# Performance work log

Measured on AMD Instinct MI355X. Metric: run time of the kernel, lower is better.

## Reference

```python
import math
import jax, jax.numpy as jnp
from jax import lax


D_MODEL = 1024
BATCH = 4
SEQ = 8192
DEPTH = 2

HEAD_DIM = 64
SB_HEADS = 8
SB_WIDTH = SB_HEADS * HEAD_DIM
SB_BLOCK = 128
MOBA_HEADS = 8
MOBA_WIDTH = MOBA_HEADS * HEAD_DIM
MOBA_BLOCK = 256
MOBA_TOPK = 3
MOBA_Q_CHUNK = 32
SWA_HEADS = 8
SWA_KV_HEADS = 2
SWA_GROUP = SWA_HEADS // SWA_KV_HEADS
SWA_WIDTH = SWA_HEADS * HEAD_DIM
SWA_KV_WIDTH = SWA_KV_HEADS * HEAD_DIM
SWA_WINDOW = 128
REL_BUCKETS = 32
REL_MAX_DIST = 128
REL_HEADS = MOBA_HEADS + SWA_HEADS
RMS_EPS = 1e-6

SPLIT_SIZES = (SB_WIDTH, SB_WIDTH, SB_WIDTH, SB_WIDTH,
               MOBA_WIDTH, MOBA_WIDTH, MOBA_WIDTH, MOBA_WIDTH,
               SWA_WIDTH, SWA_KV_WIDTH, SWA_KV_WIDTH, SWA_WIDTH,
               D_MODEL, D_MODEL, D_MODEL)
D_IN = sum(SPLIT_SIZES)


def rms_norm(x, w):
    xf = x.astype(jnp.float32)
    y = xf * lax.rsqrt(jnp.mean(xf * xf, axis=-1, keepdims=True) + RMS_EPS)
    return (y * w.astype(jnp.float32)).astype(x.dtype)


def _split_columns(u):
    parts, off = [], 0
    for n in SPLIT_SIZES:
        parts.append(u[..., off:off + n])
        off += n
    return parts


def _rel_bucket(dist):
    max_exact = REL_BUCKETS // 2
    n = jnp.maximum(dist, 0)
    nf = jnp.maximum(n, 1).astype(jnp.float32)
    large = max_exact + (jnp.log(nf / max_exact) / math.log(REL_MAX_DIST / max_exact)
                         * (REL_BUCKETS - max_exact)).astype(jnp.int32)
    large = jnp.minimum(large, REL_BUCKETS - 1)
    return jnp.where(n < max_exact, n, large)


def stick_breaking_attention(q, k, v):
    B, H, S, dh = q.shape
    nq = S // SB_BLOCK
    scale = dh ** -0.5
    qb = q.reshape(B, H, nq, SB_BLOCK, dh).transpose(2, 0, 1, 3, 4)
    kpos = jnp.arange(S)

    def block(args):
        qi, i = args
        qpos = i * SB_BLOCK + jnp.arange(SB_BLOCK)
        z = jnp.einsum('bhqd,bhkd->bhqk', qi, k).astype(jnp.float32) * scale
        past = kpos[None, :] < qpos[:, None]
        log_1m = jnp.where(past, jax.nn.log_sigmoid(-z), 0.0)
        between = lax.cumsum(log_1m, axis=3, reverse=True) - log_1m
        w = jnp.where(past, jnp.exp(jax.nn.log_sigmoid(z) + between), 0.0)
        return jnp.einsum('bhqk,bhkd->bhqd', w.astype(v.dtype), v)

    out = lax.map(block, (qb, jnp.arange(nq)))
    return out.transpose(1, 2, 0, 3, 4).reshape(B, H, S, dh)


def moba_attention(q, k, v, rel_table):
    B, H, S, dh = q.shape
    scale = dh ** -0.5
    nb = -(-S // MOBA_BLOCK)
    pad = nb * MOBA_BLOCK - S
    padding = ((0, 0), (0, 0), (0, pad), (0, 0))
    kb = jnp.pad(k, padding).reshape(B, H, nb, MOBA_BLOCK, dh)
    vb = jnp.pad(v, padding).reshape(B, H, nb, MOBA_BLOCK, dh)
    kmean = kb.astype(jnp.float32).mean(axis=3).astype(k.dtype)

    pos = jnp.arange(S)
    own = pos // MOBA_BLOCK
    gate = jnp.einsum('bhsd,bhnd->bhsn', q, kmean).astype(jnp.float32)
    past_blk = jnp.arange(nb)[None, :] < own[:, None]
    gate = jnp.where(past_blk, gate, -jnp.inf)
    k_sel = min(MOBA_TOPK, nb)
    _, idx = lax.top_k(gate, k_sel)
    valid = idx < own[:, None]

    nc = S // MOBA_Q_CHUNK
    C = MOBA_Q_CHUNK
    qc = q.reshape(B, H, nc, C, dh).transpose(2, 0, 1, 3, 4)
    idxc = idx.reshape(B, H, nc, C, k_sel).transpose(2, 0, 1, 3, 4)
    validc = valid.reshape(B, H, nc, C, k_sel).transpose(2, 0, 1, 3, 4)
    table = rel_table.T
    bi = jnp.arange(B)[:, None, None, None]
    hi = jnp.arange(H)[None, :, None, None]
    offs = jnp.arange(MOBA_BLOCK)
    n_sel = k_sel * MOBA_BLOCK

    def chunk(args):
        qi, ii, vi, c = args
        start = c * C
        qpos = start + jnp.arange(C)
        ob = start // MOBA_BLOCK
        ks = kb[bi, hi, ii].reshape(B, H, C, n_sel, dh)
        vs = vb[bi, hi, ii].reshape(B, H, C, n_sel, dh)
        kpos_sel = (ii[..., None] * MOBA_BLOCK + offs).reshape(B, H, C, n_sel)
        s_sel = jnp.einsum('bhqd,bhqkd->bhqk', qi, ks).astype(jnp.float32) * scale
        s_sel = s_sel + table[hi, _rel_bucket(qpos[:, None] - kpos_sel)]
        s_sel = jnp.where(jnp.repeat(vi, MOBA_BLOCK, axis=-1), s_sel, -jnp.inf)
        ko = lax.dynamic_index_in_dim(kb, ob, axis=2, keepdims=False)
        vo = lax.dynamic_index_in_dim(vb, ob, axis=2, keepdims=False)
        d_own = qpos[:, None] - (ob * MOBA_BLOCK + offs)[None, :]
        s_own = jnp.einsum('bhqd,bhkd->bhqk', qi, ko).astype(jnp.float32) * scale
        s_own = jnp.where(d_own >= 0, s_own + table[:, _rel_bucket(d_own)], -jnp.inf)
        p = jax.nn.softmax(jnp.concatenate([s_sel, s_own], axis=-1), axis=-1).astype(v.dtype)
        return (jnp.einsum('bhqk,bhqkd->bhqd', p[..., :n_sel], vs)
                + jnp.einsum('bhqk,bhkd->bhqd', p[..., n_sel:], vo))

    out = lax.map(chunk, (qc, idxc, validc, jnp.arange(nc)))
    return out.transpose(1, 2, 0, 3, 4).reshape(B, H, S, dh)


def swa_attention(q, k, v, sinks, rel_table):
    B, S, Hq, dh = q.shape
    W = SWA_WINDOW
    nb = S // W
    scale = dh ** -0.5
    qb = q.reshape(B, nb, W, SWA_KV_HEADS, SWA_GROUP, dh)
    kb = k.reshape(B, nb, W, SWA_KV_HEADS, dh)
    vb = v.reshape(B, nb, W, SWA_KV_HEADS, dh)
    prev = ((0, 0), (1, 0), (0, 0), (0, 0), (0, 0))
    kw = jnp.concatenate([jnp.pad(kb, prev)[:, :-1], kb], axis=2)
    vw = jnp.concatenate([jnp.pad(vb, prev)[:, :-1], vb], axis=2)
    s = jnp.einsum('bnqhgd,bnchd->bnhgqc', qb, kw).astype(jnp.float32) * scale
    ci = jnp.arange(2 * W)[None, :]
    dist = jnp.arange(W)[:, None] + W - ci
    bias = rel_table[_rel_bucket(dist)].astype(jnp.float32)
    bias = bias.transpose(2, 0, 1).reshape(SWA_KV_HEADS, SWA_GROUP, W, 2 * W)
    in_band = (dist >= 0) & (dist < W)
    key_exists = (jnp.arange(nb)[:, None] * W - W + ci) >= 0
    mask = in_band[None] & key_exists[:, None, :]
    s = jnp.where(mask[None, :, None, None], s + bias, -jnp.inf)
    sink = sinks.astype(jnp.float32).reshape(SWA_KV_HEADS, SWA_GROUP)[None, None, :, :, None, None]
    m = jnp.maximum(s.max(axis=-1, keepdims=True), sink)
    e = jnp.exp(s - m)
    p = (e / (e.sum(axis=-1, keepdims=True) + jnp.exp(sink - m))).astype(v.dtype)
    out = jnp.einsum('bnhgqc,bnchd->bnqhgd', p, vw)
    return out.reshape(B, S, Hq, dh)


def hybrid_layer(x, norm_w, w_in, w_proj_a, w_proj_b, w_proj_c, w_out, sinks, rel_bias):
    B, S, _ = x.shape
    h = rms_norm(x, norm_w)
    u = jnp.einsum('bsd,de->bse', h, w_in)
    (qa, ka, va, ga, qb, kb, vb, gb, qc, kc, vc, gc, ma, mb, mc) = _split_columns(u)

    def bhsd(t, n):
        return t.reshape(B, S, n, HEAD_DIM).transpose(0, 2, 1, 3)

    ya = stick_breaking_attention(bhsd(qa, SB_HEADS), bhsd(ka, SB_HEADS), bhsd(va, SB_HEADS))
    ya = ya.transpose(0, 2, 1, 3).reshape(B, S, SB_WIDTH)
    yb = moba_attention(bhsd(qb, MOBA_HEADS), bhsd(kb, MOBA_HEADS), bhsd(vb, MOBA_HEADS),
                        rel_bias[:, :MOBA_HEADS])
    yb = yb.transpose(0, 2, 1, 3).reshape(B, S, MOBA_WIDTH)
    yc = swa_attention(qc.reshape(B, S, SWA_HEADS, HEAD_DIM),
                       kc.reshape(B, S, SWA_KV_HEADS, HEAD_DIM),
                       vc.reshape(B, S, SWA_KV_HEADS, HEAD_DIM),
                       sinks, rel_bias[:, MOBA_HEADS:])
    yc = yc.reshape(B, S, SWA_WIDTH)

    ya = jnp.einsum('bse,ed->bsd', ya * jax.nn.silu(ga), w_proj_a)
    yb = jnp.einsum('bse,ed->bsd', yb * jax.nn.silu(gb), w_proj_b)
    yc = jnp.einsum('bse,ed->bsd', yc * jax.nn.silu(gc), w_proj_c)
    merged = jax.nn.sigmoid(ma) * ya + jax.nn.sigmoid(mb) * yb + jax.nn.sigmoid(mc) * yc
    return x + jnp.einsum('bsd,de->bse', merged, w_out)


def setup_inputs(seed: int = 0) -> dict:
    key = jax.random.key(seed)
    ks = jax.random.split(key, 10)
    f32 = jnp.float32
    x = jax.random.normal(ks[0], (BATCH, SEQ, D_MODEL), f32)
    norm_w = 1.0 + 0.02 * jax.random.normal(ks[1], (DEPTH, D_MODEL), f32)
    w_in = jax.random.normal(ks[2], (DEPTH, D_MODEL, D_IN), f32) * D_MODEL ** -0.5
    w_proj_a = jax.random.normal(ks[3], (DEPTH, SB_WIDTH, D_MODEL), f32) * SB_WIDTH ** -0.5
    w_proj_b = jax.random.normal(ks[4], (DEPTH, MOBA_WIDTH, D_MODEL), f32) * MOBA_WIDTH ** -0.5
    w_proj_c = jax.random.normal(ks[5], (DEPTH, SWA_WIDTH, D_MODEL), f32) * SWA_WIDTH ** -0.5
    w_out = jax.random.normal(ks[6], (DEPTH, D_MODEL, D_MODEL), f32) * D_MODEL ** -0.5
    sinks = 0.5 * jax.random.normal(ks[7], (DEPTH, SWA_HEADS), f32)
    rel_bias = 0.5 * jax.random.normal(ks[8], (REL_BUCKETS, REL_HEADS), f32)
    final_norm_w = 1.0 + 0.02 * jax.random.normal(ks[9], (D_MODEL,), f32)
    return {"x": x, "norm_w": norm_w, "w_in": w_in, "w_proj_a": w_proj_a,
            "w_proj_b": w_proj_b, "w_proj_c": w_proj_c, "w_out": w_out,
            "sinks": sinks, "rel_bias": rel_bias, "final_norm_w": final_norm_w}


def reference(x, norm_w, w_in, w_proj_a, w_proj_b, w_proj_c, w_out, sinks, rel_bias, final_norm_w):
    for layer in range(DEPTH):
        x = hybrid_layer(x, norm_w[layer], w_in[layer], w_proj_a[layer], w_proj_b[layer],
                         w_proj_c[layer], w_out[layer], sinks[layer], rel_bias)
    return rms_norm(x, final_norm_w)
```

## Files before the change

### kernel.hip

```cpp
#include <hip/hip_runtime.h>
#include <hip/hip_cooperative_groups.h>
#include <cstdio>
#include <cstdint>
namespace cg = cooperative_groups;

#define LAS __attribute__((address_space(3)))
#define DI __device__ __forceinline__
typedef unsigned short bf16_t;
typedef short bf16x8 __attribute__((ext_vector_type(8)));
typedef short s16x4 __attribute__((ext_vector_type(4)));
typedef float f32x4 __attribute__((ext_vector_type(4)));
typedef float f32x16 __attribute__((ext_vector_type(16)));
typedef unsigned u32x4 __attribute__((ext_vector_type(4)));
typedef unsigned u32x2 __attribute__((ext_vector_type(2)));

constexpr int BATCH = 4, SEQ = 8192, DM = 1024, T = BATCH * SEQ, DEPTH = 2;
constexpr int DIN = 8448, NU = 5376, PITCH = 6400, XB_COL = 5376;
constexpr int C_QA = 0, C_KA = 512, C_VA = 1024, C_GA = 1536, C_QB = 2048, C_KB = 2560, C_VB = 3072, C_GB = 3584, C_QC = 4096, C_KC = 4608, C_VC = 4736, C_GC = 4864;
constexpr int C_MERGED = 512;
constexpr int C_GS = 2560;
constexpr float LOG2E = 1.4426950408889634f;
constexpr float QSCALE = 0.125f * LOG2E;
constexpr float RMS_EPS = 1e-6f;
constexpr float NEG_INF = -__builtin_huge_valf();
// ... 243 lines not shown
#pragma unroll
        for (int m = 0; m < 4; ++m) { const f32x4 q = part[ai][m]; float t = (q.x + q.y) + (q.z + q.w); t += __shfl_xor(t, 16); t += __shfl_xor(t, 32);
            rs[ai][m] = 1.0f / sqrtf(t * (1.0f / DM) + RMS_EPS); }
}
struct EpiIn {
    bf16_t* act; const float* ssq; float* kpart; bool use_rs;
    DI void operator()(f32x4 (&acc)[2][2][4][2], const pg8::GUnit& u, int wr, int wc, int fr, int fq) const {
        const int row0 = u.pm * 256 + wr * 64 + fr; const int col0 = u.pn * 256 + wc * 32 + 8 * fq;
        const bool isq = (u.pn < 2) || (u.pn == 8) || (u.pn == 9) || (u.pn == 16) || (u.pn == 17);
        const float sc = isq ? QSCALE : 1.0f;
        const bool iskb = (u.pn == 10) || (u.pn == 11);
        float rs8[2][4];
        if (use_rs) rows_rstd8(rs8, ssq, row0, fq);
        else {
#pragma unroll
            for (int ai = 0; ai < 2; ++ai)
#pragma unroll
                for (int m = 0; m < 4; ++m) rs8[ai][m] = 1.0f;
        }
        f32x4 cs[2][2];
#pragma unroll
        for (int bj = 0; bj < 2; ++bj)
#pragma unroll
            for (int n = 0; n < 2; ++n) cs[bj][n] = (f32x4){0.f, 0.f, 0.f, 0.f};
#pragma unroll
        for (int ai = 0; ai < 2; ++ai)
#pragma unroll
            for (int m = 0; m < 4; ++m) {
                const int row = row0 + ai * 128 + m * 16;
                const float rs = rs8[ai][m] * sc;
                bf16_t* rowp = act + (size_t)row * PITCH + col0;
#pragma unroll
                for (int bj = 0; bj < 2; ++bj) {
                    const f32x4 v0 = acc[ai][bj][m][0] * rs, v1 = acc[ai][bj][m][1] * rs;
                    cs[bj][0] += v0; cs[bj][1] += v1;
                    u32x4 w; w.x = cvtpk(v0[0], v0[1]); w.y = cvtpk(v0[2], v0[3]); w.z = cvtpk(v1[0], v1[1]); w.w = cvtpk(v1[2], v1[3]);
                    *(u32x4*)(rowp + bj * 128) = w;
                }
            }
        if (iskb) {
#pragma unroll
            for (int bj = 0; bj < 2; ++bj)
#pragma unroll
                for (int n = 0; n < 2; ++n)
#pragma unroll
                    for (int j = 0; j < 4; ++j) { float v = cs[bj][n][j]; v += __shfl_xor(v, 1); v += __shfl_xor(v, 2); v += __shfl_xor(v, 4); v += __shfl_xor(v, 8); cs[bj][n][j] = v; }
            if (fr == 0) {
                float* kp = kpart + ((size_t)u.pm * 2 + wr) * 512 + (u.pn - 10) * 256 + wc * 32 + 8 * fq;
#pragma unroll
                for (int bj = 0; bj < 2; ++bj) { *(f32x4*)(kp + bj * 128) = cs[bj][0]; *(f32x4*)(kp + bj * 128 + 4) = cs[bj][1]; }
            }
        }
    }
};
struct EpiMerge {
    bf16_t* act; const float* ssq; bool use_rs;
    DI void operator()(f32x4 (&acc)[2][2][4][2], const pg8::GUnit& u, int wr, int wc, int fr, int fq) const {
        const int row0 = u.pm * 256 + wr * 64 + fr; const int col0 = u.pn * 256 + wc * 32 + 8 * fq;
        const int z = u.z;
        if ((z & 1) == 0) {
            float rs8[2][4];
            if (use_rs) rows_rstd8(rs8, ssq, row0, fq);
            else {
#pragma unroll
                for (int ai = 0; ai < 2; ++ai)
#pragma unroll
                    for (int m = 0; m < 4; ++m) rs8[ai][m] = 1.0f;
            }
#pragma unroll
            for (int ai = 0; ai < 2; ++ai)
#pragma unroll
                for (int m = 0; m < 4; ++m) {
                    bf16_t* gp = act + (size_t)(row0 + ai * 128 + m * 16) * PITCH + C_GS + col0;
                    const float rs = rs8[ai][m];
#pragma unroll
                    for (int bj = 0; bj < 2; ++bj) {
                        const f32x4 v0 = acc[ai][bj][m][0] * rs, v1 = acc[ai][bj][m][1] * rs;
                        u32x4 w; w.x = cvtpk(sigmoidf_(v0[0]), sigmoidf_(v0[1])); w.y = cvtpk(sigmoidf_(v0[2]), sigmoidf_(v0[3]));
                        w.z = cvtpk(sigmoidf_(v1[0]), sigmoidf_(v1[1])); w.w = cvtpk(sigmoidf_(v1[2]), sigmoidf_(v1[3]));
                        *(u32x4*)(gp + bj * 128) = w;
                    }
                }
        } else {
#pragma unroll
            for (int ai = 0; ai < 2; ++ai) {
                u32x4 gq[4][2], mq[4][2];
#pragma unroll
                for (int m = 0; m < 4; ++m) { const bf16_t* rp = act + (size_t)(row0 + ai * 128 + m * 16) * PITCH + col0;
#pragma unroll
                    for (int bj = 0; bj < 2; ++bj) { gq[m][bj] = *(const u32x4*)(rp + C_GS + bj * 128); if (z > 1) mq[m][bj] = *(const u32x4*)(rp + C_MERGED + bj * 128); } }
#pragma unroll
                for (int m = 0; m < 4; ++m) { bf16_t* mp = act + (size_t)(row0 + ai * 128 + m * 16) * PITCH + C_MERGED + col0;
#pragma unroll
                    for (int bj = 0; bj < 2; ++bj) {
                        const u32x4 g = gq[m][bj];
                        const f32x4 a0 = acc[ai][bj][m][0], a1 = acc[ai][bj][m][1];
                        float r0 = bflo(g.x) * a0[0], r1 = bfhi(g.x) * a0[1], r2 = bflo(g.y) * a0[2], r3 = bfhi(g.y) * a0[3];
                        float r4 = bflo(g.z) * a1[0], r5 = bfhi(g.z) * a1[1], r6 = bflo(g.w) * a1[2], r7 = bfhi(g.w) * a1[3];
                        if (z > 1) { const u32x4 pm_ = mq[m][bj];
                            r0 += bflo(pm_.x); r1 += bfhi(pm_.x); r2 += bflo(pm_.y); r3 += bfhi(pm_.y); r4 += bflo(pm_.z); r5 += bfhi(pm_.z); r6 += bflo(pm_.w); r7 += bfhi(pm_.w); }
                        u32x4 w; w.x = cvtpk(r0, r1); w.y = cvtpk(r2, r3); w.z = cvtpk(r4, r5); w.w = cvtpk(r6, r7);
                        *(u32x4*)(mp + bj * 128) = w;
                    } }
            }
        }
    }
};
struct EpiOut {
    const float* resid; float* out; bf16_t* act; float* ssq; bool last;
    DI void operator()(f32x4 (&acc)[2][2][4][2], const pg8::GUnit& u, int wr, int wc, int fr, int fq) const {
        const int row0 = u.pm * 256 + wr * 64 + fr; const int col0 = u.pn * 256 + wc * 32 + 8 * fq;
#pragma unroll
        for (int ai = 0; ai < 2; ++ai)
#pragma unroll
            for (int m = 0; m < 4; ++m) {
                const int row = row0 + ai * 128 + m * 16;
                const size_t off = (size_t)row * DM + col0;
                float q = 0.f;
#pragma unroll
                for (int bj = 0; bj < 2; ++bj) {
                    const f32x4 b0 = *(const f32x4*)(resid + off + bj * 128), b1 = *(const f32x4*)(resid + off + bj * 128 + 4);
                    const f32x4 v0 = b0 + acc[ai][bj][m][0], v1 = b1 + acc[ai][bj][m][1];
                    *(f32x4*)(out + off + bj * 128) = v0; *(f32x4*)(out + off + bj * 128 + 4) = v1;
                    q += (v0[0] * v0[0] + v0[1] * v0[1]) + (v0[2] * v0[2] + v0[3] * v0[3]) + (v1[0] * v1[0] + v1[1] * v1[1]) + (v1[2] * v1[2] + v1[3] * v1[3]);
                    if (!last) { u32x4 w; w.x = cvtpk(v0[0], v0[1]); w.y = cvtpk(v0[2], v0[3]); w.z = cvtpk(v1[0], v1[1]); w.w = cvtpk(v1[2], v1[3]);
                        *(u32x4*)(act + (size_t)row * PITCH + XB_COL + col0 + bj * 128) = w; }
                }
                q += __shfl_xor(q, 16); q += __shfl_xor(q, 32);
                if (fq == 0) ssq[(size_t)row * 16 + u.pn * 4 + wc] = q;
            }
    }
};

struct TrItem { const float* W; bf16_t* WT; const float* ks; int N, ldwt, item; };
DI void tr_load(f32x4 (&v)[8], float (&sc)[8], const TrItem& t, int lane) {
    const int nblk = t.N / 32, kb = t.item / nblk, nb = t.item % nblk, k0 = 64 * kb, n0 = 32 * nb;
#pragma unroll
    for (int i = 0; i < 8; ++i) { const int kk = 8 * i + (lane >> 3), nn = (lane & 7) * 4; v[i] = *(const f32x4*)(t.W + (size_t)(k0 + kk) * t.N + n0 + nn); sc[i] = t.ks ? t.ks[k0 + kk] : 1.0f; }
}
DI void tr_finish(const f32x4 (&v)[8], const float (&sc)[8], const TrItem& t, LAS float* scr, int lane) {
    const int nblk = t.N / 32, kb = t.item / nblk, nb = t.item % nblk, k0 = 64 * kb, n0 = 32 * nb;
#pragma unroll
    for (int i = 0; i < 8; ++i) { const int kk = 8 * i + (lane >> 3), nn = (lane & 7) * 4; const f32x4 w = v[i] * sc[i];
        LAS float* d = scr + kk * 33 + nn; d[0] = w.x; d[1] = w.y; d[2] = w.z; d[3] = w.w; }
    asm volatile("s_waitcnt lgkmcnt(0)" ::: "memory");
    const int c = lane & 7;
#pragma unroll
    for (int j = 0; j < 4; ++j) { const int n = (lane >> 3) + 8 * j; const LAS float* s = scr + (8 * c) * 33 + n;
        u32x4 o; o.x = cvtpk(s[0 * 33], s[1 * 33]); o.y = cvtpk(s[2 * 33], s[3 * 33]); o.z = cvtpk(s[4 * 33], s[5 * 33]); o.w = cvtpk(s[6 * 33], s[7 * 33]);
        *(u32x4*)(t.WT + (size_t)(n0 + n) * t.ldwt + k0 + 8 * c) = o; }
    asm volatile("s_waitcnt lgkmcnt(0)" ::: "memory");
}

#define MFMA32(a, b, c) __builtin_amdgcn_mfma_f32_32x32x16_bf16((a), (b), (c), 0, 0, 0)
typedef short v4i16_t __attribute__((ext_vector_type(4)));
DI s16x4 vtr(LAS const unsigned char* p) { return __builtin_bit_cast(s16x4, __builtin_amdgcn_ds_read_tr16_b64_v4i16((LAS v4i16_t*)p)); }
DI bf16x8 pack8(const f32x16& x, const int s) {
    u32x4 p; p.x = cvtpk(x[8 * s], x[8 * s + 1]); p.y = cvtpk(x[8 * s + 2], x[8 * s + 3]); p.z = cvtpk(x[8 * s + 4], x[8 * s + 5]); p.w = cvtpk(x[8 * s + 6], x[8 * s + 7]);
    return __builtin_bit_cast(bf16x8, p);
}
DI void qk_tile(f32x16& p0, f32x16& p1, LAS const unsigned char* Ks, const bf16x8 (&qf)[4], int r, int h) {
#pragma unroll
    for (int s = 0; s < 4; ++s) {
        const bf16x8 k0 = *(LAS const bf16x8*)(Ks + (2 * s + h) * 1024 + r * 16);
        const bf16x8 k1 = *(LAS const bf16x8*)(Ks + (2 * s + h) * 1024 + 512 + r * 16);
        p0 = MFMA32(k0, qf[s], p0); p1 = MFMA32(k1, qf[s], p1);
    }
}
DI void pv_tile(f32x16& o0, f32x16& o1, LAS const unsigned char* Vs, const f32x16& p0, const f32x16& p1, int lane) {
    const int h = lane >> 5;
    LAS const unsigned char* vb = Vs + (4 * h + ((lane & 15) >> 2)) * 64 + ((lane >> 4) & 1) * 32 + (lane & 3) * 8;
#pragma unroll
    for (int kh = 0; kh < 2; ++kh)
#pragma unroll
        for (int s2 = 0; s2 < 2; ++s2) {
            const bf16x8 pb = kh ? pack8(p1, s2) : pack8(p0, s2);
            const int ro = (32 * kh + 16 * s2) * 64;
            const s16x4 l0 = vtr(vb + ro), h0 = vtr(vb + ro + 512), l1 = vtr(vb + 4096 + ro), h1 = vtr(vb + 4096 + ro + 512);
            const bf16x8 v0 = (bf16x8){l0[0], l0[1], l0[2], l0[3], h0[0], h0[1], h0[2], h0[3]};
            const bf16x8 v1 = (bf16x8){l1[0], l1[1], l1[2], l1[3], h1[0], h1[1], h1[2], h1[3]};
            o0 = MFMA32(v0, pb, o0); o1 = MFMA32(v1, pb, o1);
        }
}
DI float xhalf_max(float m) { auto rr = __builtin_amdgcn_permlane32_swap(__float_as_uint(m), __float_as_uint(m), false, false); return fmaxf(__uint_as_float(rr[0]), __uint_as_float(rr[1])); }
DI float xhalf_sum(float v) { auto rr = __builtin_amdgcn_permlane32_swap(__float_as_uint(v), __float_as_uint(v), false, false); return __uint_as_float(rr[0]) + __uint_as_float(rr[1]); }
DI float xhalf_other(float v) { const unsigned b = __float_as_uint(v); auto rr = __builtin_amdgcn_permlane32_swap(b, b, false, false); return __uint_as_float(rr[0] ^ rr[1] ^ b); }
DI void store_pair16(bf16_t* base32, u32x2 wa, u32x2 wb, int k, int h) {
    auto rx = __builtin_amdgcn_permlane32_swap(wa.x, wb.x, false, false);
    auto ry = __builtin_amdgcn_permlane32_swap(wa.y, wb.y, false, false);
    u32x4 w; w.x = rx[0]; w.y = ry[0]; w.z = rx[1]; w.w = ry[1];
    *(u32x4*)(base32 + 8 * (2 * k + h)) = w;
}
DI float silu_(float g) { return g * fast_rcp(1.f + fast_exp2(-g * LOG2E)); }
DI void write_y(const f32x16& o0, const f32x16& o1, float scale, const bf16_t* grow, bf16_t* yrow, int h) {
#pragma unroll
    for (int dh = 0; dh < 2; ++dh) {
        u32x2 w[4];
#pragma unroll
        for (int grp = 0; grp < 4; ++grp) {
            const int d0 = 32 * dh + 8 * grp + 4 * h;
            const u32x2 g = *(const u32x2*)(grow + d0);
            const f32x16& o = dh ? o1 : o0;
            const float y0 = o[4 * grp + 0] * scale * silu_(bflo(g.x)), y1 = o[4 * grp + 1] * scale * silu_(bfhi(g.x));
            const float y2 = o[4 * grp + 2] * scale * silu_(bflo(g.y)), y3 = o[4 * grp + 3] * scale * silu_(bfhi(g.y));
            w[grp].x = cvtpk(y0, y1); w[grp].y = cvtpk(y2, y3);
        }
        store_pair16(yrow + 32 * dh, w[0], w[1], 0, h);
        store_pair16(yrow + 32 * dh, w[2], w[3], 1, h);
    }
}
DI void load_q(bf16x8 (&qf)[4], const bf16_t* qrow, int h) {
#pragma unroll
    for (int s = 0; s < 4; ++s) qf[s] = *(const bf16x8*)(qrow + 16 * s + 8 * h);
}

DI void coop_load_tiles(const bf16_t* kbase, int vdelta, int t_hi, int nt, LAS unsigned char* lds, int wid, int lane) {
#pragma unroll 1
    for (int s0 = 0; s0 < nt; s0 += 4) {
        u32x4 kr[4], vr[4];
#pragma unroll
        for (int s = 0; s < 4; ++s) if (s0 + s < nt) { const bf16_t* src = kbase + (size_t)((t_hi - s0 - s) * 64 + lane) * PITCH + 8 * wid; kr[s] = *(const u32x4*)src; vr[s] = *(const u32x4*)(src + vdelta); }
#pragma unroll
        for (int s = 0; s < 4; ++s) if (s0 + s < nt) { *(LAS u32x4*)(lds + (s0 + s) * 16384 + wid * 1024 + lane * 16) = kr[s];
            *(LAS u32x4*)(lds + (s0 + s) * 16384 + 8192 + (wid >> 2) * 4096 + lane * 64 + (wid & 3) * 16) = vr[s]; }
    }
}
DI void sb_wg_unit(bf16_t* act, int b, int hh, int Qb, LAS unsigned char* lds, volatile LAS unsigned* ctl, int tid, int wid, int lane) {
    const int r = lane & 31, h = lane >> 5;
    const int Q = Qb * 256, q0 = Q + 32 * wid, qpos = q0 + r;
    const size_t rowq = (size_t)b * SEQ + qpos;
    bf16x8 qf[4]; load_q(qf, act + rowq * PITCH + C_QA + hh * 64, h);
    f32x16 o0, o1;
#pragma unroll
    for (int i = 0; i < 16; ++i) { o0[i] = 0.f; o1[i] = 0.f; }
    float C = 1.f;
    const bf16_t* kgb = act + (size_t)b * SEQ * PITCH + C_KA + hh * 64;
    int t = q0 >> 6;
    bool done = false;
    int t_top = (Q >> 6) + 3;
#pragma unroll 1
    for (;;) {
        const int t_bot = (t_top - 7) > 0 ? (t_top - 7) : 0, nt = t_top - t_bot + 1;
        __syncthreads();
        if (tid == 0) ctl[7] = 0u;
        coop_load_tiles(kgb, C_VA - C_KA, t_top, nt, lds, wid, lane);
        __syncthreads();
#pragma unroll 1
        while (!done && t >= t_bot) {
            const int kv0 = t * 64;
            LAS const unsigned char* Ks = lds + (t_top - t) * 16384; LAS const unsigned char* Vs = Ks + 8192;
            f32x16 p0, p1;
#pragma unroll
            for (int i = 0; i < 16; ++i) { p0[i] = 0.f; p1[i] = 0.f; }
            qk_tile(p0, p1, Ks, qf, r, h);
            const bool diag = (kv0 + 63 >= q0);
            f32x16 F0, F1;
#pragma unroll
            for (int i = 0; i < 16; ++i) {
                const int kl = (i & 3) + 8 * (i >> 2) + 4 * h;
                { const float e = fast_exp2(fminf(p0[i], 60.f)); const float f = fast_rcp(1.f + e);
                  const bool valid = !diag || (kv0 + kl < qpos); F0[i] = valid ? f : 1.f; p0[i] = valid ? e * f : 0.f; }
                { const float e = fast_exp2(fminf(p1[i], 60.f)); const float f = fast_rcp(1.f + e);
                  const bool valid = !diag || (kv0 + 32 + kl < qpos); F1[i] = valid ? f : 1.f; p1[i] = valid ? e * f : 0.f; }
            }
            float G[8], Go[8];
#pragma unroll
            for (int g = 0; g < 4; ++g) { G[g] = (F0[4 * g] * F0[4 * g + 1]) * (F0[4 * g + 2] * F0[4 * g + 3]); G[4 + g] = (F1[4 * g] * F1[4 * g + 1]) * (F1[4 * g + 2] * F1[4 * g + 3]); }
#pragma unroll
            for (int g = 0; g < 8; ++g) Go[g] = xhalf_other(G[g]);
            float run = C; float A[8];
#pragma unroll
            for (int g = 7; g >= 0; --g) { A[g] = run * (h == 0 ? Go[g] : 1.f); run *= (G[g] * Go[g]); }
#pragma unroll
            for (int g = 0; g < 4; ++g) {
                { float bt = A[g]; p0[4 * g + 3] *= bt; bt *= F0[4 * g + 3]; p0[4 * g + 2] *= bt; bt *= F0[4 * g + 2]; p0[4 * g + 1] *= bt; bt *= F0[4 * g + 1]; p0[4 * g] *= bt; }
                { float bt = A[4 + g]; p1[4 * g + 3] *= bt; bt *= F1[4 * g + 3]; p1[4 * g + 2] *= bt; bt *= F1[4 * g + 2]; p1[4 * g + 1] *= bt; bt *= F1[4 * g + 1]; p1[4 * g] *= bt; }
            }
            C = run;
            pv_tile(o0, o1, Vs, p0, p1, lane);
            if (__all(C < 1.17549435e-38f)) done = true;
            --t;
        }
        if (t < 0) done = true;
        if (!done && lane == 0) ctl[7] = 1u;
        __syncthreads();
        if (ctl[7] == 0u) break;
        t_top = t_bot - 1;
    }
    write_y(o0, o1, 1.0f, act + rowq * PITCH + C_GA + hh * 64, act + rowq * PITCH + C_QA + hh * 64, h);
}
DI void swa_wg_unit(bf16_t* act, int b, int hk, int Qb, const float* sinks_l, LAS const float* tabS, LAS unsigned char* lds, int wid, int lane) {
    const int r = lane & 31, h = lane >> 5;
    const int Q = Qb * 256, q0 = Q + 32 * wid, qpos = q0 + r;
    const size_t rowq = (size_t)b * SEQ + qpos;
    const int t_hi = (Q >> 6) + 3, t_lo = (Q >= 128) ? ((Q - 128) >> 6) : 0;
    __syncthreads();
    coop_load_tiles(act + (size_t)b * SEQ * PITCH + C_KC + hk * 64, C_VC - C_KC, t_hi, t_hi - t_lo + 1, lds, wid, lane);
    __syncthreads();
    const int tlo = (q0 >= 127) ? ((q0 - 127) >> 6) : 0;
#pragma unroll 1
    for (int g = 0; g < 4; ++g) {
        const int hq = 4 * hk + g;
        LAS const float* tab = tabS + hq * 128;
        bf16x8 qf[4]; load_q(qf, act + rowq * PITCH + C_QC + hq * 64, h);
        f32x16 o0, o1;
#pragma unroll
// ... 174 lines not shown
            wq[dh][k].x = rx[0]; wq[dh][k].y = ry[0]; wq[dh][k].z = rx[1]; wq[dh][k].w = ry[1];
        }
    }
    if (live) {
        bf16_t* prow = act + rowq * PITCH + (slot < 3 ? (C_KA + (slot * 8 + hh) * 64) : (C_KC + hh * 64));
#pragma unroll
        for (int dh = 0; dh < 2; ++dh)
#pragma unroll
            for (int k = 0; k < 2; ++k) *(u32x4*)(prow + 32 * dh + 8 * (2 * k + h)) = wq[dh][k];

        if (h == 0) { float* mp = ml + ((rowq * 8 + hh) * 4 + slot) * 2; mp[0] = m; mp[1] = l; }
    }
}
struct MobaGrp { int qpos, slot, ntiles; bool live, isdiag; };
DI bool moba_prepare(MobaGrp& G, bf16x8 (&qf)[4], const bf16_t* act, int b, int hh, int j, int total, int g, volatile LAS unsigned short* list, int lane) {
    const int r = lane & 31, h = lane >> 5;
    const int ng = 8 + ((total + 31) >> 5);
    if (g >= ng) return false;
    if (g < 8) { const int slice = 7 - g; G.qpos = j * 256 + slice * 32 + r; G.slot = 3; G.ntiles = (slice >> 1) + 1; G.live = true; G.isdiag = true; }
    else { const int gi = g - 8, idx = gi * 32 + r; G.live = idx < total; const unsigned e = list[G.live ? idx : gi * 32]; G.qpos = (int)(e & 0x1fffu); G.slot = (int)(e >> 13); G.ntiles = 4; G.isdiag = false; }
    load_q(qf, act + ((size_t)b * SEQ + G.qpos) * PITCH + C_QB + hh * 64, h);
    return true;
}
DI void moba_block_phase(bf16_t* act, const unsigned* sel, float* ml, unsigned* qctr, LAS const float* tabM, LAS unsigned char* lds, int tid, int wid, int lane) {
    volatile LAS unsigned* ctl = (volatile LAS unsigned*)(lds + LDS_CTL);
    volatile LAS unsigned short* list = (volatile LAS unsigned short*)(lds + 65536);
    unsigned* gctr = (unsigned*)(LAS unsigned*)(lds + LDS_CTL + 5 * 4);
    if (tid == 0) ctl[6] = __hip_atomic_fetch_add(qctr, 1u, __ATOMIC_RELAXED, __HIP_MEMORY_SCOPE_AGENT);
    for (;;) {
        __syncthreads();
        const unsigned u = ctl[6];
        if (u >= 1024u) break;
        const int j = (int)(u >> 5), bh = (int)(u & 31u), b = bh >> 3, hh = bh & 7;
        const unsigned* selp = sel + (size_t)bh * SEQ;
        const int C = (31 - j) * 32, base = (j + 1) * 256 + wid * C;
        unsigned words[16];
#pragma unroll
        for (int k = 0; k < 16; ++k) { const int idx = k * 64 + lane; const unsigned w = selp[base + (idx < C ? idx : 0)]; words[k] = (idx < C) ? w : 0u; }
        {
            const bf16_t* kb = act + ((size_t)b * SEQ + j * 256 + lane) * PITCH + C_KB + hh * 64 + 8 * wid;
            u32x4 kreg[4], vreg[4];
#pragma unroll
            for (int t = 0; t < 4; ++t) { kreg[t] = *(const u32x4*)(kb + (size_t)t * 64 * PITCH); vreg[t] = *(const u32x4*)(kb + (size_t)t * 64 * PITCH + (C_VB - C_KB)); }
#pragma unroll
            for (int t = 0; t < 4; ++t) { *(LAS u32x4*)(lds + t * 8192 + wid * 1024 + lane * 16) = kreg[t];
                *(LAS u32x4*)(lds + 32768 + t * 8192 + (wid >> 2) * 4096 + lane * 64 + (wid & 3) * 16) = vreg[t]; }
        }
        int cnt = 0;
#pragma unroll
        for (int k = 0; k < 16; ++k) cnt += __popcll(__ballot(((words[k] >> j) & 1u) != 0u));
        if (lane == 0) ctl[8 + wid] = (unsigned)cnt;
        if (tid == 0) ctl[5] = 0u;
        __syncthreads();
        unsigned nxt_unit = 0u;
        if (tid == 0) nxt_unit = __hip_atomic_fetch_add(qctr, 1u, __ATOMIC_RELAXED, __HIP_MEMORY_SCOPE_AGENT);
        int off = 0, total = 0;
#pragma unroll
        for (int w = 0; w < 8; ++w) { const int c = (int)ctl[8 + w]; off += (w < wid) ? c : 0; total += c; }
#pragma unroll
        for (int k = 0; k < 16; ++k) {
            const bool match = ((words[k] >> j) & 1u) != 0u;
            const unsigned long long mask = __ballot(match);
            if (match) list[off + __popcll(mask & ((1ull << lane) - 1ull))] = (unsigned short)((unsigned)(base + k * 64 + lane) | ((unsigned)__popc(words[k] & ((1u << j) - 1u)) << 13));
            off += __popcll(mask);
        }
        __syncthreads();
        LAS const float* tab = tabM + hh * 132;
        MobaGrp Ga; bf16x8 qa[4];
        for (;;) {
            int g = 0; if (lane == 0) g = (int)__hip_atomic_fetch_add(gctr, 1u, __ATOMIC_RELAXED, __HIP_MEMORY_SCOPE_WORKGROUP);
            g = __builtin_amdgcn_readfirstlane(g);
            if (!moba_prepare(Ga, qa, act, b, hh, j, total, g, list, lane)) break;
            moba_group(act, ml, b, hh, j, Ga.qpos, Ga.slot, qa, Ga.live, Ga.isdiag, Ga.ntiles, tab, lds, lane);
        }
        if (tid == 0) ctl[6] = nxt_unit;
    }
}
DI void moba_combine_token(bf16_t* act, const unsigned* sel, const float* ml, int tok, int lane) {
    const int hh = lane >> 3, ch = lane & 7;
    const int b = tok >> 13, qpos = tok & (SEQ - 1);
    bf16_t* rowp = act + (size_t)tok * PITCH;
    const unsigned word = sel[(size_t)(b * 8 + hh) * SEQ + qpos];
    const f32x4* mlp = (const f32x4*)(ml + ((size_t)tok * 8 + hh) * 8);
    const f32x4 a = mlp[0], c = mlp[1];
    const u32x4 v3 = *(const u32x4*)(rowp + C_KC + hh * 64 + ch * 8);
    u32x4 vs[3];
#pragma unroll
    for (int s = 0; s < 3; ++s) vs[s] = *(const u32x4*)(rowp + C_KA + (s * 8 + hh) * 64 + ch * 8);
    const u32x4 g = *(const u32x4*)(rowp + C_GB + hh * 64 + ch * 8);
    const int ns = __popc(word);
    const float m0 = ns > 0 ? a.x : NEG_INF, m1 = ns > 1 ? a.z : NEG_INF, m2 = ns > 2 ? c.x : NEG_INF, m3 = c.z;
    const float M = fmaxf(fmaxf(m0, m1), fmaxf(m2, m3));
    const float w0 = ns > 0 ? a.y * fast_exp2(m0 - M) : 0.f, w1 = ns > 1 ? a.w * fast_exp2(m1 - M) : 0.f, w2 = ns > 2 ? c.y * fast_exp2(m2 - M) : 0.f, w3 = c.w * fast_exp2(m3 - M);
    const float inv = fast_rcp((w0 + w1) + (w2 + w3));
    float acc[8];
    acc[0] = w3 * bflo(v3.x); acc[1] = w3 * bfhi(v3.x); acc[2] = w3 * bflo(v3.y); acc[3] = w3 * bfhi(v3.y); acc[4] = w3 * bflo(v3.z); acc[5] = w3 * bfhi(v3.z); acc[6] = w3 * bflo(v3.w); acc[7] = w3 * bfhi(v3.w);
#pragma unroll
    for (int s = 0; s < 3; ++s) {
        const float w = s == 0 ? w0 : (s == 1 ? w1 : w2);
        const bool use = s < ns;
        u32x4 v = vs[s]; if (!use) v = (u32x4){0u, 0u, 0u, 0u};
        acc[0] += w * bflo(v.x); acc[1] += w * bfhi(v.x); acc[2] += w * bflo(v.y); acc[3] += w * bfhi(v.y); acc[4] += w * bflo(v.z); acc[5] += w * bfhi(v.z); acc[6] += w * bflo(v.w); acc[7] += w * bfhi(v.w);
    }
    u32x4 y;
    y.x = cvtpk(acc[0] * inv * silu_(bflo(g.x)), acc[1] * inv * silu_(bfhi(g.x))); y.y = cvtpk(acc[2] * inv * silu_(bflo(g.y)), acc[3] * inv * silu_(bfhi(g.y)));
    y.z = cvtpk(acc[4] * inv * silu_(bflo(g.z)), acc[5] * inv * silu_(bfhi(g.z))); y.w = cvtpk(acc[6] * inv * silu_(bflo(g.w)), acc[7] * inv * silu_(bfhi(g.w)));
    *(u32x4*)(rowp + C_QB + hh * 64 + ch * 8) = y;
}

__global__ void __launch_bounds__(512, 2) hybrid_fwd(Params p) {
    extern __shared__ __attribute__((aligned(16))) unsigned char lds_raw[];
    cg::grid_group grid = cg::this_grid();
    LAS unsigned char* lds = (LAS unsigned char*)lds_raw;
    const int G = gridDim.x, wg = blockIdx.x;
#define PHASE_VARS \
    int tid = threadIdx.x; asm volatile("" : "+v"(tid)); \
    const int lane = tid & 63, wid = __builtin_amdgcn_readfirstlane(tid >> 6); \
    const int gw = wg * 8 + wid, NGW = G * 8; (void)gw; (void)NGW; (void)lane; \
    size_t zoff_ = 0; asm volatile("" : "+s"(zoff_)); unsigned char* ws = p.ws + zoff_; \
    bf16_t* win = (bf16_t*)(ws + WS_WIN); bf16_t* wp = (bf16_t*)(ws + WS_WP); bf16_t* wo = (bf16_t*)(ws + WS_WO); (void)win; (void)wp; (void)wo; \
    float* ssq = (float*)(ws + WS_SSQ); float* kpart = (float*)(ws + WS_KPART); bf16_t* act = (bf16_t*)(ws + WS_ACT); (void)ssq; (void)kpart; (void)act; \
    LAS float* tabM = (LAS float*)(lds + LDS_TABM); LAS float* tabS = (LAS float*)(lds + LDS_TABS); (void)tabM; (void)tabS;

    if (threadIdx.x < 16) ((LAS unsigned*)(lds + LDS_CTL))[threadIdx.x] = 0u;
    __syncthreads();
    const XcdBarrier xbar = xcd_barrier_post((unsigned*)(p.ws + WS_CTL), (volatile LAS unsigned*)(lds + LDS_CTL));
#define GRID_BAR() xcd_barrier(xbar)
    if (p.sinks[0] > 1.0e30f) grid.sync();
    { PHASE_VARS
    for (int idx = tid; idx < 8 * 129; idx += 512) {
        const int hh = idx / 129, d = idx - hh * 129;
        int bk = d; if (d >= 16) { bk = 16 + (int)(logf((float)d / 16.0f) / 2.0794415416798357f * 16.0f); if (bk > 31) bk = 31; }
        tabM[hh * 132 + d] = p.rel_bias[bk * 16 + hh] * LOG2E;
        if (d < 128) tabS[hh * 128 + d] = p.rel_bias[bk * 16 + 8 + hh] * LOG2E;
    }

    {
        LAS float* scr = (LAS float*)(lds + wid * 16384);
        constexpr int I_IN = (DM / 64) * (DIN / 32), I_P = (512 / 64) * (DM / 32), I_O = (DM / 64) * (DM / 32);
        constexpr int PER_L = I_IN + 3 * I_P + I_O;
        auto decode = [&](int it) {
            TrItem t; const int l = it / PER_L; int rr = it - l * PER_L;
            if (rr < I_IN) { t.W = p.w_in + (size_t)l * DM * DIN; t.N = DIN; t.WT = win + (size_t)l * DIN * DM; t.ldwt = DM; t.ks = p.norm_w + l * DM; t.item = rr; return t; }
            rr -= I_IN;
            if (rr < 3 * I_P) { const int br = rr / I_P; rr -= br * I_P; t.W = (br == 0 ? p.w_pa : br == 1 ? p.w_pb : p.w_pc) + (size_t)l * 512 * DM; t.N = DM;
                t.WT = wp + ((size_t)(l * 3 + br) * 1024) * 1024; t.ldwt = 1024; t.ks = nullptr; t.item = rr; return t; }
            rr -= 3 * I_P;
            t.W = p.w_out + (size_t)l * DM * DM; t.N = DM; t.WT = wo + (size_t)l * DM * DM; t.ldwt = DM; t.ks = nullptr; t.item = rr; return t;
        };
        {
            f32x4 va[8], vb[8]; float sa[8], sb[8];
            int it = gw;
            TrItem ta, tb;
            if (it < DEPTH * PER_L) { ta = decode(it); tr_load(va, sa, ta, lane); }
            while (it < DEPTH * PER_L) {
                const int itn = it + NGW; const bool hn = itn < DEPTH * PER_L;
                if (hn) { tb = decode(itn); tr_load(vb, sb, tb, lane); }
                tr_finish(va, sa, ta, scr, lane);
                if (!hn) break;
                const int itn2 = itn + NGW; const bool hn2 = itn2 < DEPTH * PER_L;
                if (hn2) { ta = decode(itn2); tr_load(va, sa, ta, lane); }
                tr_finish(vb, sb, tb, scr, lane);
                if (!hn2) break;
                it = itn2;
            }
        }
        {
#define XROW_LOAD(V, R) do { _Pragma("unroll") for (int j = 0; j < 4; ++j) V[j] = ((const f32x4*)(p.x + (size_t)(R) * DM) + lane)[64 * j]; } while (0)
#define XROW_DONE(V, R) do { float s_ = 0.f; _Pragma("unroll") for (int j = 0; j < 4; ++j) s_ += (V[j].x * V[j].x + V[j].y * V[j].y) + (V[j].z * V[j].z + V[j].w * V[j].w); \
            s_ = wave_sum(s_); const float rn_ = 1.0f / sqrtf(s_ * (1.0f / DM) + RMS_EPS); \
            u32x2* o8_ = (u32x2*)(act + (size_t)(R) * PITCH + XB_COL) + lane; \
            _Pragma("unroll") for (int j = 0; j < 4; ++j) { u32x2 w_; w_.x = cvtpk(V[j].x * rn_, V[j].y * rn_); w_.y = cvtpk(V[j].z * rn_, V[j].w * rn_); o8_[64 * j] = w_; } \
            if (lane < 16) ssq[(size_t)(R) * 16 + lane] = (lane == 0) ? s_ : 0.f; } while (0)
            f32x4 va[4], vb[4], vc[4];
            const int last = T - 1;
            int r0 = gw;
            XROW_LOAD(va, r0 < T ? r0 : last);
            XROW_LOAD(vb, r0 + NGW < T ? r0 + NGW : last);
            while (r0 < T) {
                XROW_LOAD(vc, r0 + 2 * NGW < T ? r0 + 2 * NGW : last);
                XROW_DONE(va, r0);
                if (r0 + NGW >= T) break;
                XROW_LOAD(va, r0 + 3 * NGW < T ? r0 + 3 * NGW : last);
                XROW_DONE(vb, r0 + NGW);
                if (r0 + 2 * NGW >= T) break;
                XROW_LOAD(vb, r0 + 4 * NGW < T ? r0 + 4 * NGW : last);
                XROW_DONE(vc, r0 + 2 * NGW);
                r0 += 3 * NGW;
            }
#undef XROW_LOAD
#undef XROW_DONE
        }
    }
    }
    GRID_BAR();

#pragma unroll 1
    for (int layer = 0; layer < DEPTH; ++layer) {
        { PHASE_VARS
          const char* win_l = (const char*)(win + (size_t)layer * DIN * DM);
          SchedIn S; S.O.init(T / 256, NU / 256, G, wg); S.act = (const char*)act; S.win = win_l;
          EpiIn E{act, ssq, kpart, layer != 0};
          pg8::gemm_phase<EpiIn, SchedIn>(lds, PITCH, DM, S, E); }
        GRID_BAR();
        {
            PHASE_VARS
            unsigned* sel = (unsigned*)(ws + WS_SEL);
            for (int u4 = gw; u4 < 2048; u4 += NGW) {
                const int hh = (u4 >> 6) & 7, b = u4 >> 9;
                bf16x8 khi[4], klo[4]; moba_kmean_frags(khi, klo, kpart, b, hh, lane);
                moba_sel_quad(act, khi, klo, sel, b, hh, (u4 & 63) * 128, lane);
            }
            volatile LAS unsigned* ctl = (volatile LAS unsigned*)(lds + LDS_CTL);
            for (int u = wg; u < 1024; u += G) {
                const int Qb = u & 31, hh = (u >> 5) & 7, b = u >> 8;
                sb_wg_unit(act, b, hh, Qb, lds, ctl, tid, wid, lane);
            }
            for (int u = wg; u < 256; u += G) {
                const int Qb = u & 31, hk = (u >> 5) & 1, b = u >> 6;
                swa_wg_unit(act, b, hk, Qb, p.sinks + layer * 8, tabS, lds, wid, lane);
            }
        }
        GRID_BAR();
        {
            PHASE_VARS
            moba_block_phase(act, (const unsigned*)(ws + WS_SEL), (float*)(ws + WS_ML), (unsigned*)(ws + WS_CTL) + XCD_BAR_WORDS + layer, tabM, lds, tid, wid, lane);
        }
        GRID_BAR();
        {
            PHASE_VARS
            for (int tok = gw; tok < T; tok += 2 * NGW) {
                moba_combine_token(act, (const unsigned*)(ws + WS_SEL), (const float*)(ws + WS_ML), tok, lane);
                if (tok + NGW < T) moba_combine_token(act, (const unsigned*)(ws + WS_SEL), (const float*)(ws + WS_ML), tok + NGW, lane);
            }
        }
        GRID_BAR();
        { PHASE_VARS
          const char* win_l = (const char*)(win + (size_t)layer * DIN * DM);
          const char* wp_l = (const char*)(wp + (size_t)layer * 3 * 1024 * 1024);
          SchedMerge S; S.O.init(T / 256, DM / 256, G, wg); S.act = (const char*)act; S.win = win_l; S.wp = wp_l;
          EpiMerge E{act, ssq, layer != 0};
          pg8::gemm_phase<EpiMerge, SchedMerge>(lds, PITCH, DM, S, E); }
        GRID_BAR();
        { PHASE_VARS
          const char* wo_l = (const char*)(wo + (size_t)layer * DM * DM);
          SchedOut S; S.O.init(T / 256, DM / 256, G, wg); S.act = (const char*)act; S.wo = wo_l;
          EpiOut E{layer == 0 ? p.x : (const float*)p.out, p.out, act, ssq, layer == DEPTH - 1};
          pg8::gemm_phase<EpiOut, SchedOut>(lds, PITCH, DM, S, E); }
        GRID_BAR();
    }
    PHASE_VARS
    for (int row = gw; row < T; row += 2 * NGW) {
        const int row2 = (row + NGW < T) ? row + NGW : row;
        f32x4* xr = (f32x4*)(p.out + (size_t)row * DM) + lane; f32x4* xr2 = (f32x4*)(p.out + (size_t)row2 * DM) + lane;
        const f32x4* wr_ = (const f32x4*)(p.fnw) + lane;
        f32x4 v[4], v2[4], w[4];
#pragma unroll
        for (int j = 0; j < 4; ++j) { v[j] = xr[64 * j]; v2[j] = xr2[64 * j]; w[j] = wr_[64 * j]; }
        const float rs = row_rstd(ssq, row), rs2 = row_rstd(ssq, row2);
#pragma unroll
        for (int j = 0; j < 4; ++j) { xr[64 * j] = v[j] * rs * w[j]; if (row2 != row) xr2[64 * j] = v2[j] * rs2 * w[j]; }
    }
}

extern "C" void kernel_launch(void* const* d_in, const int* in_sizes, int n_in, void* d_out, int out_size, void* d_ws, size_t ws_size, hipStream_t stream) {
    static int grid = 0;
    if (grid == 0) {
        if (n_in != 10 || in_sizes[0] != T * DM || out_size != T * DM || ws_size < WS_END) { fprintf(stderr, "kernel_launch: unexpected shapes / workspace (%d inputs, ws %zu)\n", n_in, ws_size); grid = -1; return; }
        int dev = 0, cus = 0, per_cu = 0;
        (void)hipGetDevice(&dev);
        (void)hipDeviceGetAttribute(&cus, hipDeviceAttributeMultiprocessorCount, dev);
        if (hipFuncSetAttribute((const void*)hybrid_fwd, hipFuncAttributeMaxDynamicSharedMemorySize, LDS_BYTES) != hipSuccess) { fprintf(stderr, "kernel_launch: hipFuncSetAttribute failed\n"); grid = -1; return; }
        if (hipOccupancyMaxActiveBlocksPerMultiprocessor(&per_cu, (const void*)hybrid_fwd, 512, LDS_BYTES) != hipSuccess || per_cu < 1) { fprintf(stderr, "kernel_launch: occupancy query says %d\n", per_cu); per_cu = 1; }
        (void)hipGetLastError();
        grid = cus * (per_cu > 1 ? 1 : per_cu);
        if (grid <= 0) grid = 256;
    }
    if (grid < 0) return;
    Params p{};
    p.x = (const float*)d_in[0]; p.norm_w = (const float*)d_in[1]; p.w_in = (const float*)d_in[2]; p.w_pa = (const float*)d_in[3]; p.w_pb = (const float*)d_in[4];
    p.w_pc = (const float*)d_in[5]; p.w_out = (const float*)d_in[6]; p.sinks = (const float*)d_in[7]; p.rel_bias = (const float*)d_in[8]; p.fnw = (const float*)d_in[9];
    p.out = (float*)d_out; p.ws = (unsigned char*)d_ws;
    if (hipMemsetAsync((unsigned char*)d_ws + WS_CTL, 0, (size_t)(XCD_BAR_WORDS + 64) * 4, stream) != hipSuccess) { fprintf(stderr, "kernel_launch: hipMemsetAsync of the control words failed\n"); return; }
    void* args[] = {&p};
    hipError_t e = hipLaunchCooperativeKernel((const void*)hybrid_fwd, dim3(grid), dim3(512), args, LDS_BYTES, stream);
    if (e != hipSuccess) fprintf(stderr, "kernel_launch: cooperative launch failed: %s (grid %d)\n", hipGetErrorString(e), grid);
}
```

Baseline: 2.458 ms.

## Defer layer-1 weight transposition into idle workgroups after layer-0 input GEMM

The prologue now transposes and converts only layer 0's weights. Layer 1's weight tiles are processed during layer 0 by workgroups left idle in the tail of the input-projection GEMM, so they are ready before the next grid barrier. The aim is to shorten the serial prologue by filling GEMM tail imbalance with useful work. The x-row RMS normalisation loop also changes from triple to double buffering, and the deferred transposes add memory traffic that can compete with the GEMM tail.

```diff
diff --git a/kernel.hip b/kernel.hip
--- a/kernel.hip
+++ b/kernel.hip
@@ -419,6 +419,22 @@
     asm volatile("s_waitcnt lgkmcnt(0)" ::: "memory");
 }
 
+DI TrItem tr_decode(const Params& p, bf16_t* win, bf16_t* wp, bf16_t* wo, int it) {
+    constexpr int I_IN = (DM / 64) * (DIN / 32), I_P = (512 / 64) * (DM / 32), I_O = (DM / 64) * (DM / 32);
+    constexpr int PER_L = I_IN + 3 * I_P + I_O;
+    TrItem t; const int l = it / PER_L; int rr = it - l * PER_L;
+    if (rr < I_IN) { t.W = p.w_in + (size_t)l * DM * DIN; t.N = DIN; t.WT = win + (size_t)l * DIN * DM; t.ldwt = DM; t.ks = p.norm_w + l * DM; t.item = rr; return t; }
+    rr -= I_IN;
+    if (rr < 3 * I_P) { const int br = rr / I_P; rr -= br * I_P; t.W = (br == 0 ? p.w_pa : br == 1 ? p.w_pb : p.w_pc) + (size_t)l * 512 * DM; t.N = DM;
+        t.WT = wp + ((size_t)(l * 3 + br) * 1024) * 1024; t.ldwt = 1024; t.ks = nullptr; t.item = rr; return t; }
+    rr -= 3 * I_P;
+    t.W = p.w_out + (size_t)l * DM * DM; t.N = DM; t.WT = wo + (size_t)l * DM * DM; t.ldwt = DM; t.ks = nullptr; t.item = rr; return t;
+}
+DI void weight_tiles_simple(const Params& p, bf16_t* win, bf16_t* wp, bf16_t* wo, LAS float* scr, int first, int end, int stride, int lane) {
+#pragma unroll 1
+    for (int it = first; it < end; it += stride) { f32x4 va[8]; float sa[8]; const TrItem ta = tr_decode(p, win, wp, wo, it); tr_load(va, sa, ta, lane); tr_finish(va, sa, ta, scr, lane); }
+}
+
 #define MFMA32(a, b, c) __builtin_amdgcn_mfma_f32_32x32x16_bf16((a), (b), (c), 0, 0, 0)
 typedef short v4i16_t __attribute__((ext_vector_type(4)));
 DI s16x4 vtr(LAS const unsigned char* p) { return __builtin_bit_cast(s16x4, __builtin_amdgcn_ds_read_tr16_b64_v4i16((LAS v4i16_t*)p)); }
@@ -899,13 +915,13 @@
             f32x4 va[8], vb[8]; float sa[8], sb[8];
             int it = gw;
             TrItem ta, tb;
-            if (it < DEPTH * PER_L) { ta = decode(it); tr_load(va, sa, ta, lane); }
-            while (it < DEPTH * PER_L) {
-                const int itn = it + NGW; const bool hn = itn < DEPTH * PER_L;
+            if (it < PER_L) { ta = decode(it); tr_load(va, sa, ta, lane); }
+            while (it < PER_L) {
+                const int itn = it + NGW; const bool hn = itn < PER_L;
                 if (hn) { tb = decode(itn); tr_load(vb, sb, tb, lane); }
                 tr_finish(va, sa, ta, scr, lane);
                 if (!hn) break;
-                const int itn2 = itn + NGW; const bool hn2 = itn2 < DEPTH * PER_L;
+                const int itn2 = itn + NGW; const bool hn2 = itn2 < PER_L;
                 if (hn2) { ta = decode(itn2); tr_load(va, sa, ta, lane); }
                 tr_finish(vb, sb, tb, scr, lane);
                 if (!hn2) break;
@@ -913,30 +929,45 @@
             }
         }
         {
-#define XROW_LOAD(V, R) do { _Pragma("unroll") for (int j = 0; j < 4; ++j) V[j] = ((const f32x4*)(p.x + (size_t)(R) * DM) + lane)[64 * j]; } while (0)
-#define XROW_DONE(V, R) do { float s_ = 0.f; _Pragma("unroll") for (int j = 0; j < 4; ++j) s_ += (V[j].x * V[j].x + V[j].y * V[j].y) + (V[j].z * V[j].z + V[j].w * V[j].w); \
-            s_ = wave_sum(s_); const float rn_ = 1.0f / sqrtf(s_ * (1.0f / DM) + RMS_EPS); \
-            u32x2* o8_ = (u32x2*)(act + (size_t)(R) * PITCH + XB_COL) + lane; \
-            _Pragma("unroll") for (int j = 0; j < 4; ++j) { u32x2 w_; w_.x = cvtpk(V[j].x * rn_, V[j].y * rn_); w_.y = cvtpk(V[j].z * rn_, V[j].w * rn_); o8_[64 * j] = w_; } \
-            if (lane < 16) ssq[(size_t)(R) * 16 + lane] = (lane == 0) ? s_ : 0.f; } while (0)
-            f32x4 va[4], vb[4], vc[4];
-            const int last = T - 1;
-            int r0 = gw;
-            XROW_LOAD(va, r0 < T ? r0 : last);
-            XROW_LOAD(vb, r0 + NGW < T ? r0 + NGW : last);
-            while (r0 < T) {
-                XROW_LOAD(vc, r0 + 2 * NGW < T ? r0 + 2 * NGW : last);
-                XROW_DONE(va, r0);
-                if (r0 + NGW >= T) break;
-                XROW_LOAD(va, r0 + 3 * NGW < T ? r0 + 3 * NGW : last);
-                XROW_DONE(vb, r0 + NGW);
-                if (r0 + 2 * NGW >= T) break;
-                XROW_LOAD(vb, r0 + 4 * NGW < T ? r0 + 4 * NGW : last);
-                XROW_DONE(vc, r0 + 2 * NGW);
-                r0 += 3 * NGW;
-            }
-#undef XROW_LOAD
-#undef XROW_DONE
+            f32x4 va[4], vb[4];
+            int row = gw;
+            if (row < T) {
+#pragma unroll
+                for (int j = 0; j < 4; ++j) va[j] = ((const f32x4*)(p.x + (size_t)row * DM) + lane)[64 * j];
+            }
+            while (row < T) {
+                const int rn_ = row + NGW; const bool hn = rn_ < T;
+                if (hn) {
+#pragma unroll
+                    for (int j = 0; j < 4; ++j) vb[j] = ((const f32x4*)(p.x + (size_t)rn_ * DM) + lane)[64 * j];
+                }
+                { float s = 0.f;
+#pragma unroll
+                  for (int j = 0; j < 4; ++j) s += (va[j].x * va[j].x + va[j].y * va[j].y) + (va[j].z * va[j].z + va[j].w * va[j].w);
+                  s = wave_sum(s);
+                  const float rn = 1.0f / sqrtf(s * (1.0f / DM) + RMS_EPS);
+                  u32x2* o8 = (u32x2*)(act + (size_t)row * PITCH + XB_COL) + lane;
+#pragma unroll
+                  for (int j = 0; j < 4; ++j) { u32x2 w; w.x = cvtpk(va[j].x * rn, va[j].y * rn); w.y = cvtpk(va[j].z * rn, va[j].w * rn); o8[64 * j] = w; }
+                  if (lane < 16) ssq[(size_t)row * 16 + lane] = (lane == 0) ? s : 0.f; }
+                if (!hn) break;
+                const int rn2_ = rn_ + NGW; const bool hn2 = rn2_ < T;
+                if (hn2) {
+#pragma unroll
+                    for (int j = 0; j < 4; ++j) va[j] = ((const f32x4*)(p.x + (size_t)rn2_ * DM) + lane)[64 * j];
+                }
+                { float s = 0.f;
+#pragma unroll
+                  for (int j = 0; j < 4; ++j) s += (vb[j].x * vb[j].x + vb[j].y * vb[j].y) + (vb[j].z * vb[j].z + vb[j].w * vb[j].w);
+                  s = wave_sum(s);
+                  const float rn = 1.0f / sqrtf(s * (1.0f / DM) + RMS_EPS);
+                  u32x2* o8 = (u32x2*)(act + (size_t)rn_ * PITCH + XB_COL) + lane;
+#pragma unroll
+                  for (int j = 0; j < 4; ++j) { u32x2 w; w.x = cvtpk(vb[j].x * rn, vb[j].y * rn); w.y = cvtpk(vb[j].z * rn, vb[j].w * rn); o8[64 * j] = w; }
+                  if (lane < 16) ssq[(size_t)rn_ * 16 + lane] = (lane == 0) ? s : 0.f; }
+                if (!hn2) break;
+                row = rn2_;
+            }
         }
     }
     }
@@ -949,6 +980,15 @@
           SchedIn S; S.O.init(T / 256, NU / 256, G, wg); S.act = (const char*)act; S.win = win_l;
           EpiIn E{act, ssq, kpart, layer != 0};
           pg8::gemm_phase<EpiIn, SchedIn>(lds, PITCH, DM, S, E); }
+        if (layer == 0) {
+          PHASE_VARS
+          int first_idle = (T / 256) * (NU / 256) - 10 * G; if (first_idle < 0 || first_idle >= G) first_idle = 0;
+          if (wg >= first_idle) {
+              constexpr int I_IN = (DM / 64) * (DIN / 32), I_P = (512 / 64) * (DM / 32), I_O = (DM / 64) * (DM / 32);
+              constexpr int PER_L = I_IN + 3 * I_P + I_O;
+              weight_tiles_simple(p, win, wp, wo, (LAS float*)(lds + wid * 16384), PER_L + (wg - first_idle) * 8 + wid, 2 * PER_L, (G - first_idle) * 8, lane);
+          }
+        }
         GRID_BAR();
         {
             PHASE_VARS
```

Result: no change. 2.412 ms (-1.9%).
